# Optimization experiments

Measured on AMD Instinct MI355X. Metric: run time of the kernel, lower is better.

The kernel has to match this reference:

```python
"""Two consecutive layers of a bidirectional hybrid encoder trunk with parallel head groups.

Each layer: adaLN-modulated RMSNorm -> one combined input projection whose columns are split among
three head groups (A: grouped-query attention with per-head RMS-normed q/k and 2-D axial rotary over the
token grid; B: differential attention with 1-D rotary; C: bidirectional HGRN2 gated linear recurrence with
state expansion, chunkwise) -> concatenation over head groups -> one output projection -> gated residual add;
then adaLN-modulated RMSNorm -> squared-ReLU MLP -> gated residual add. One final RMSNorm.

Inputs:  x (BATCH, SEQ, D_MODEL) float32, c (BATCH, D_MODEL) float32 conditioning vector, plus weights.
Output:  (BATCH, SEQ, D_MODEL).
"""
import math
import jax, jax.numpy as jnp
from jax import lax
import numpy as np

D_MODEL = 1024
BATCH = 32
SEQ = 2048
DEPTH = 2

HEAD_DIM = 64
GRID_W = 64
Q_BLOCK = 128
ROPE_THETA = 10000.0
EPS = 1e-6
FORGET_FLOOR = 1e-6

A_HEADS = 6
A_KV_HEADS = 2
B_HEADS = 6
B_QK_DIM = HEAD_DIM // 2
C_HEADS = 4
C_KEY_DIM = 64
C_VAL_DIM = 64
C_CHUNK = 64

A_WIDTH = A_HEADS * HEAD_DIM
B_WIDTH = B_HEADS * HEAD_DIM
C_WIDTH = C_HEADS * C_VAL_DIM
MIX_WIDTH = A_WIDTH + B_WIDTH + C_WIDTH

IN_SIZES = [A_HEADS * HEAD_DIM, A_KV_HEADS * HEAD_DIM, A_KV_HEADS * HEAD_DIM,
            B_HEADS * 2 * B_QK_DIM, B_HEADS * 2 * B_QK_DIM, B_HEADS * HEAD_DIM,
            C_HEADS * C_KEY_DIM, C_HEADS * C_KEY_DIM, C_HEADS * C_KEY_DIM,
            C_HEADS * C_VAL_DIM, C_HEADS * C_VAL_DIM]
IN_TOTAL = sum(IN_SIZES)
D_FF = 4 * D_MODEL


def rms_norm(x, gain=None):
    xf = x.astype(jnp.float32)
    y = xf * lax.rsqrt(jnp.mean(xf * xf, axis=-1, keepdims=True) + EPS)
    if gain is not None:
        y = y * gain.astype(jnp.float32)
    return y.astype(x.dtype)


def rope_angles(pos, dim):
    inv = ROPE_THETA ** (-jnp.arange(0, dim, 2, dtype=jnp.float32) / dim)
    return pos.astype(jnp.float32)[:, None] * inv[None, :]


def apply_rope(x, ang):
    shape = (1, ang.shape[0]) + (1,) * (x.ndim - 3) + (ang.shape[1],)
    cos = jnp.cos(ang).reshape(shape)
    sin = jnp.sin(ang).reshape(shape)
    xf = x.astype(jnp.float32)
    x1, x2 = jnp.split(xf, 2, axis=-1)
    out = jnp.concatenate([x1 * cos - x2 * sin, x1 * sin + x2 * cos], axis=-1)
    return out.astype(x.dtype)


def axial_rope(x, ang_row, ang_col):
    half = x.shape[-1] // 2
    return jnp.concatenate([apply_rope(x[..., :half], ang_row), apply_rope(x[..., half:], ang_col)], axis=-1)


def blocked_attention(q, k, v):
    B, S, H, dq = q.shape
    Hkv = k.shape[2]
    G = H // Hkv
    dv = v.shape[-1]
    nb = S // Q_BLOCK
    scale = dq ** -0.5
    qb = q.reshape(B, nb, Q_BLOCK, Hkv, G, dq).transpose(1, 0, 2, 3, 4, 5)

    def one_block(qblk):
        s = jnp.einsum('bqkgd,bskd->bkgqs', qblk, k).astype(jnp.float32) * scale
        p = jax.nn.softmax(s, axis=-1).astype(v.dtype)
        return jnp.einsum('bkgqs,bskd->bqkgd', p, v)

    o = lax.map(one_block, qb)
    return o.transpose(1, 0, 2, 3, 4, 5).reshape(B, S, H, dv)


def hgrn2_chunk_scan(q, logf, k, v):
    B, S, H, dk = q.shape
    dv = v.shape[-1]
    n = S // C_CHUNK

    def to_chunks(a):
        return a.reshape(B, n, C_CHUNK, H, a.shape[-1]).transpose(1, 0, 3, 2, 4)

    mask = jnp.tril(jnp.ones((C_CHUNK, C_CHUNK), dtype=bool))[None, None, :, :, None]

    def step(state, inp):
        qi, gi, ki, vi = inp
        bcum = jnp.cumsum(gi, axis=2)
        diff = bcum[:, :, :, None, :] - bcum[:, :, None, :, :]
        decay = jnp.where(mask, jnp.exp(jnp.where(mask, diff, 0.0)), 0.0)
        scores = jnp.einsum('bhtd,bhtsd,bhsd->bhts', qi, decay, ki)
        o = jnp.einsum('bhts,bhse->bhte', scores, vi) + jnp.einsum('bhtd,bhde->bhte', qi * jnp.exp(bcum), state)
        blast = bcum[:, :, -1:, :]
        new_state = jnp.exp(blast[:, :, 0, :])[..., None] * state + jnp.einsum('bhsd,bhse->bhde', ki * jnp.exp(blast - bcum), vi)
        return new_state, o

    init = jnp.zeros((B, H, dk, dv), jnp.float32)
    _, o = lax.scan(step, init, (to_chunks(q), to_chunks(logf), to_chunks(k), to_chunks(v)))
    return o.transpose(1, 0, 3, 2, 4).reshape(B, S, H, dv)


def mixer_axial_gqa(zq, zk, zv, qk_gains, ang_row, ang_col):
    B, S, _ = zq.shape
    q = rms_norm(zq.reshape(B, S, A_HEADS, HEAD_DIM), qk_gains[0])
    k = rms_norm(zk.reshape(B, S, A_KV_HEADS, HEAD_DIM), qk_gains[1])
    v = zv.reshape(B, S, A_KV_HEADS, HEAD_DIM)
    q = axial_rope(q, ang_row, ang_col)
    k = axial_rope(k, ang_row, ang_col)
    return blocked_attention(q, k, v).reshape(B, S, A_WIDTH)


def mixer_diff_attention(zq, zk, zv, lam_params, subln_gain, lam_init, ang):
    B, S, _ = zq.shape
    q = apply_rope(zq.reshape(B, S, B_HEADS, 2, B_QK_DIM), ang)
    k = apply_rope(zk.reshape(B, S, B_HEADS, 2, B_QK_DIM), ang)
    v = zv.reshape(B, S, B_HEADS, HEAD_DIM)
    lp = lam_params.astype(jnp.float32)
    lam = jnp.exp(jnp.sum(lp[0] * lp[1])) - jnp.exp(jnp.sum(lp[2] * lp[3])) + lam_init
    o1 = blocked_attention(q[:, :, :, 0], k[:, :, :, 0], v)
    o2 = blocked_attention(q[:, :, :, 1], k[:, :, :, 1], v)
    o = o1 - lam.astype(o1.dtype) * o2
    o = rms_norm(o, subln_gain) * (1.0 - lam_init)
    return o.reshape(B, S, B_WIDTH)


def mixer_hgrn2(zq, zf_fwd, zf_bwd, zi, zg, lb, norm_gain):
    B, S, _ = zq.shape

    def heads(a, d):
        return a.reshape(B, S, C_HEADS, d).astype(jnp.float32)

    q = jax.nn.silu(heads(zq, C_KEY_DIM)) * (C_KEY_DIM ** -0.5)
    v = heads(zi, C_VAL_DIM)
    lb = lb.reshape(C_HEADS, C_KEY_DIM)

    def gates(zf):
        zf = heads(zf, C_KEY_DIM)
        f = lb + (1.0 - lb) * jax.nn.sigmoid(zf)
        logf = jnp.log(jnp.maximum(f, FORGET_FLOOR))
        key = (1.0 - lb) * jax.nn.sigmoid(-zf)
        return logf, key

    logf_f, k_f = gates(zf_fwd)
    logf_b, k_b = gates(zf_bwd)
    flip = lambda a: jnp.flip(a, axis=1)
    o_f = hgrn2_chunk_scan(q, logf_f, k_f, v)
    o_b = flip(hgrn2_chunk_scan(flip(q), flip(logf_b), flip(k_b), flip(v)))
    o = rms_norm(o_f + o_b, norm_gain) * jax.nn.silu(heads(zg, C_VAL_DIM))
    return o.reshape(B, S, C_WIDTH).astype(zq.dtype)


def setup_inputs(seed: int = 0) -> dict:
    key = jax.random.key(seed)
    ks = jax.random.split(key, 14)
    nrm = jax.random.normal
    f32 = jnp.float32
    return {
        "x": nrm(ks[0], (BATCH, SEQ, D_MODEL), f32),
        "c": nrm(ks[1], (BATCH, D_MODEL), f32),
        "w_mod": nrm(ks[2], (DEPTH, D_MODEL, 6 * D_MODEL), f32) * (0.5 * D_MODEL ** -0.5),
        "b_mod": nrm(ks[3], (DEPTH, 6 * D_MODEL), f32) * 0.02,
        "w_in": nrm(ks[4], (DEPTH, D_MODEL, IN_TOTAL), f32) * (D_MODEL ** -0.5),
        "a_qk_norm": 1.0 + 0.02 * nrm(ks[5], (DEPTH, 2, HEAD_DIM), f32),
        "diff_lambda": 0.1 * nrm(ks[6], (DEPTH, 4, B_QK_DIM), f32),
        "diff_subln": 1.0 + 0.02 * nrm(ks[7], (DEPTH, HEAD_DIM), f32),
        "hgrn_lower_bounds": 0.1 * nrm(ks[8], (DEPTH, C_HEADS * C_KEY_DIM), f32),
        "hgrn_norm": 1.0 + 0.02 * nrm(ks[9], (DEPTH, C_VAL_DIM), f32),
        "w_out": nrm(ks[10], (DEPTH, MIX_WIDTH, D_MODEL), f32) * (MIX_WIDTH ** -0.5),
        "w_ff1": nrm(ks[11], (DEPTH, D_MODEL, D_FF), f32) * (D_MODEL ** -0.5),
        "w_ff2": nrm(ks[12], (DEPTH, D_FF, D_MODEL), f32) * (D_FF ** -0.5),
        "final_norm": 1.0 + 0.02 * nrm(ks[13], (D_MODEL,), f32),
    }


def reference(x, c, w_mod, b_mod, w_in, a_qk_norm, diff_lambda, diff_subln, hgrn_lower_bounds, hgrn_norm, w_out, w_ff1, w_ff2, final_norm):
    S = x.shape[1]
    rows = S // GRID_W
    t = jnp.arange(S)
    row = jnp.repeat(jnp.arange(rows), GRID_W)
    col = jnp.tile(jnp.arange(GRID_W), rows)
    ang_row = rope_angles(row, HEAD_DIM // 2)
    ang_col = rope_angles(col, HEAD_DIM // 2)
    ang_1d = rope_angles(t, B_QK_DIM)

    lbp = jax.nn.softmax(hgrn_lower_bounds.astype(jnp.float32), axis=0)
    lbs = jnp.clip(jnp.cumsum(lbp, axis=0) - lbp[0:1], 0.0, 1.0)

    split_idx = [int(i) for i in np.cumsum(IN_SIZES)[:-1]]
    cond = jax.nn.silu(c)
    for l in range(DEPTH):
        mod = cond @ w_mod[l] + b_mod[l]
        sh1, sc1, g1, sh2, sc2, g2 = [m[:, None, :] for m in jnp.split(mod, 6, axis=-1)]

        h = rms_norm(x) * (1.0 + sc1) + sh1
        z = h @ w_in[l]
        aq, ak, av, bq, bk, bv, cq, cff, cfb, ci, cg = jnp.split(z, split_idx, axis=-1)
        o_a = mixer_axial_gqa(aq, ak, av, a_qk_norm[l], ang_row, ang_col)
        lam_init = 0.8 - 0.6 * math.exp(-0.3 * l)
        o_b = mixer_diff_attention(bq, bk, bv, diff_lambda[l], diff_subln[l], lam_init, ang_1d)
        o_c = mixer_hgrn2(cq, cff, cfb, ci, cg, lbs[l], hgrn_norm[l])
        x = x + g1 * (jnp.concatenate([o_a, o_b, o_c], axis=-1) @ w_out[l])

        h = rms_norm(x) * (1.0 + sc2) + sh2
        x = x + g2 * (jnp.square(jax.nn.relu(h @ w_ff1[l])) @ w_ff2[l])
    return rms_norm(x, final_norm)
```

## Files before the change

kernel.hip:

```cpp
#include <hip/hip_runtime.h>
#include <hip/hip_cooperative_groups.h>
#include <hip/hip_bf16.h>
#include <cstdio>
#include <cstdint>
#include <cmath>
namespace cg = cooperative_groups;
namespace pg8 {
#define PG8_LAS __attribute__((address_space(3)))
typedef unsigned short bf16_t;
typedef short bf16x8 __attribute__((ext_vector_type(8)));
typedef float f32x4 __attribute__((ext_vector_type(4)));
typedef unsigned u32x4 __attribute__((ext_vector_type(4)));
constexpr int BM = 256, BK = 64, HALF = 128, HTB = HALF * BK * 2  , STAGE_BYTES = 8 * HTB, NXCD = 8, WGM = 8;

__host__ __device__ __forceinline__ int lds_byte(int r, int c) { const int st = (r >> 4) * 2 + (c >> 5), rr = r & 15, cc = c & 31, ob = rr * 64 + cc * 2; return st * 1024 + (ob ^ (((ob >> 9) & 1) << 5)); }
__host__ __device__ __forceinline__ void stage_rc(int b, int& R, int& C) { const int st = b / 1024, sb = b % 1024, swz = sb ^ (((sb >> 9) & 1) << 5); R = (st >> 1) * 16 + swz / 64; C = (st & 1) * 32 + (swz % 64) / 2; }
__host__ __device__ __forceinline__ int perm32(int rho) { const int n = rho >> 4, i = rho & 15; return 8 * (i >> 2) + 4 * n + (i & 3); }

struct Unit { int pm, pn; };
struct Gemm { const bf16_t* A; const bf16_t* Bt; int M, N, K; };

struct StaticOrder {
    int nM, nN, nwg, G, c;
    __host__ __device__ void init(int M, int N, int G_, int c_) { nM = M / BM; nN = N / BM; nwg = nM * nN; G = G_; c = c_; }
// ... 465 lines not shown
        v4u o; o.x = pkbf(s[0 * 33], s[1 * 33]); o.y = pkbf(s[2 * 33], s[3 * 33]); o.z = pkbf(s[4 * 33], s[5 * 33]); o.w = pkbf(s[6 * 33], s[7 * 33]);
        *(v4u*)(WT + (size_t)(n0 + n) * K + k0 + 8 * c) = o; }
    asm volatile("s_waitcnt lgkmcnt(0)" ::: "memory");
}

__device__ __forceinline__ void phase_prologue(const Params& p, LAS unsigned char* lds, int tid, int lane, int wave) {
    const int G = gridDim.x;
    float* MOD = (float*)(p.ws + WS_MOD);
    LAS float* SC = (LAS float*)lds;
    for (int u = blockIdx.x; u < 2 * (NMOD / 64); u += G) {
        const int l = u / (NMOD / 64), cg0 = (u % (NMOD / 64)) * 64;
        for (int i = tid; i < BATCH * DM; i += NTHR) { const float cv = p.c[i]; SC[i] = cv * sigmoidf_(cv); }
        __syncthreads();
        float acc[32];
#pragma unroll
        for (int b = 0; b < 32; ++b) acc[b] = 0.f;
        const float* wp = p.w_mod + ((size_t)l * DM + wave * 128) * NMOD + cg0 + lane;
        for (int k4 = 0; k4 < 128; k4 += 4) {
            const float w0 = wp[(size_t)(k4 + 0) * NMOD], w1 = wp[(size_t)(k4 + 1) * NMOD], w2 = wp[(size_t)(k4 + 2) * NMOD], w3 = wp[(size_t)(k4 + 3) * NMOD];
#pragma unroll
            for (int b = 0; b < 32; ++b) { const f32x4 s = *(const LAS f32x4*)(SC + b * DM + wave * 128 + k4); acc[b] += s[0] * w0 + s[1] * w1 + s[2] * w2 + s[3] * w3; }
        }
        __syncthreads();
        LAS float* RED = (LAS float*)lds;
#pragma unroll
        for (int b = 0; b < 32; ++b) RED[(wave * 32 + b) * 64 + lane] = acc[b];
        __syncthreads();
#pragma unroll
        for (int bb = 0; bb < 4; ++bb) { const int b = wave * 4 + bb; float s = 0.f;
#pragma unroll
            for (int w = 0; w < 8; ++w) s += RED[(w * 32 + b) * 64 + lane];
            MOD[((size_t)l * BATCH + b) * NMOD + cg0 + lane] = s + p.b_mod[l * NMOD + cg0 + lane]; }
        __syncthreads();
    }
    {
        float* ROPE = (float*)(p.ws + WS_ROPE);
        for (int i = blockIdx.x * NTHR + tid; i < 2048 * 16; i += G * NTHR) {
            const int pos = i >> 4, j = i & 15;
            const double inv = exp2(-(double)j * (13.287712379549449 / 16.0));
            const double rev = (double)pos * inv * 0.15915494309189535;
            const float fr = (float)(rev - floor(rev));
            ROPE[2 * i] = __builtin_amdgcn_cosf(fr); ROPE[2 * i + 1] = __builtin_amdgcn_sinf(fr);
        }
    }
    {
        LAS float* scr = (LAS float*)(lds + wave * 16384);
        const int gw = blockIdx.x * NWAVES + wave, NGW = G * NWAVES;
        constexpr int I_IN = (DM / 64) * (NIN / 32), I_OUT = (DM / 64) * (DM / 32), I_F1 = (DM / 64) * (DFF / 32), I_F2 = (DFF / 64) * (DM / 32);
        constexpr int PER_L = I_IN + I_OUT + I_F1 + I_F2;
        for (int it = gw; it < 2 * PER_L; it += NGW) {
            const int l = it / PER_L; int r = it % PER_L;
            if (r < I_IN) { p0_transpose_item(p.w_in + (size_t)l * DM * NIN, DM, NIN, (bfu*)(p.ws + WS_WIN) + (size_t)l * NIN * DM, scr, r, lane); continue; } r -= I_IN;
            if (r < I_OUT) { p0_transpose_item(p.w_out + (size_t)l * DM * DM, DM, DM, (bfu*)(p.ws + WS_WOUT) + (size_t)l * DM * DM, scr, r, lane); continue; } r -= I_OUT;
            if (r < I_F1) { p0_transpose_item(p.w_ff1 + (size_t)l * DM * DFF, DM, DFF, (bfu*)(p.ws + WS_WFF1) + (size_t)l * DFF * DM, scr, r, lane); continue; } r -= I_F1;
            p0_transpose_item(p.w_ff2 + (size_t)l * DFF * DM, DFF, DM, (bfu*)(p.ws + WS_WFF2) + (size_t)l * DM * DFF, scr, r, lane);
        }
    }
}

__device__ __forceinline__ void phase_modnorm(const float* xin, const float* modl  , int off_sh, int off_sc, bfu* HN, int lane, int wave) {
    const int gw = blockIdx.x * NWAVES + wave, NGW = gridDim.x * NWAVES;
    for (int m = gw; m < M; m += NGW) {
        const f32x4* xr = (const f32x4*)(xin + (size_t)m * DM) + lane;
        const float* mb = modl + (size_t)(m >> 11) * NMOD;
        f32x4 v[4]; float s = 0.f;
#pragma unroll
        for (int j = 0; j < 4; ++j) { v[j] = xr[64 * j]; s += (v[j][0] * v[j][0] + v[j][1] * v[j][1]) + (v[j][2] * v[j][2] + v[j][3] * v[j][3]); }
        const float rs = rsqrtf(wave_sum(s) * (1.f / DM) + 1e-6f);
        unsigned long long* o8 = (unsigned long long*)(HN + (size_t)m * DM) + lane;
#pragma unroll
        for (int j = 0; j < 4; ++j) { const f32x4 sc = *((const f32x4*)(mb + off_sc) + lane + 64 * j), sh = *((const f32x4*)(mb + off_sh) + lane + 64 * j);
            const f32x4 y = v[j] * rs * (sc + 1.0f) + sh;
            o8[64 * j] = (unsigned long long)pkbf(y[0], y[1]) | ((unsigned long long)pkbf(y[2], y[3]) << 32); }
    }
}
__device__ __forceinline__ void phase_finalnorm(float* x, const float* gain, int lane, int wave) {
    const int gw = blockIdx.x * NWAVES + wave, NGW = gridDim.x * NWAVES;
    for (int m = gw; m < M; m += NGW) {
        f32x4* xr = (f32x4*)(x + (size_t)m * DM) + lane;
        f32x4 v[4]; float s = 0.f;
#pragma unroll
        for (int j = 0; j < 4; ++j) { v[j] = xr[64 * j]; s += (v[j][0] * v[j][0] + v[j][1] * v[j][1]) + (v[j][2] * v[j][2] + v[j][3] * v[j][3]); }
        const float rs = rsqrtf(wave_sum(s) * (1.f / DM) + 1e-6f);
#pragma unroll
        for (int j = 0; j < 4; ++j) { const f32x4 g = *((const f32x4*)gain + lane + 64 * j); xr[64 * j] = v[j] * rs * g; }
    }
}

__device__ __forceinline__ void unpack8(const v4u r, float (&v)[8]) {
#pragma unroll
    for (int i = 0; i < 4; ++i) { v[2 * i] = __uint_as_float(r[i] << 16); v[2 * i + 1] = __uint_as_float(r[i] & 0xffff0000u); }
}
__device__ __forceinline__ v4u pack8(const float (&v)[8]) { v4u o; o[0] = pkbf(v[0], v[1]); o[1] = pkbf(v[2], v[3]); o[2] = pkbf(v[4], v[5]); o[3] = pkbf(v[6], v[7]); return o; }
__device__ __forceinline__ void rope8(float (&v)[8], const float* tab, bool second) {
    float pv[8];
#pragma unroll
    for (int k = 0; k < 8; ++k) pv[k] = __shfl_xor(v[k], 2);
#pragma unroll
    for (int k4 = 0; k4 < 4; ++k4) { const f32x4 cs = *(const f32x4*)(tab + 4 * k4);
        const int k = 2 * k4;
        v[k] = second ? v[k] * cs[0] + pv[k] * cs[1] : v[k] * cs[0] - pv[k] * cs[1];
        v[k + 1] = second ? v[k + 1] * cs[2] + pv[k + 1] * cs[3] : v[k + 1] * cs[2] - pv[k + 1] * cs[3]; }
}
__device__ __forceinline__ void phase_post(const Params& p, int l, int lane, int wave) {
    const bfu* Z = (const bfu*)(p.ws + WS_Z); const float* ROPE = (const float*)(p.ws + WS_ROPE);
    bfu* QA = (bfu*)(p.ws + WS_QA); bfu* KA = (bfu*)(p.ws + WS_KA); bfu* QB = (bfu*)(p.ws + WS_QB); bfu* KB = (bfu*)(p.ws + WS_KB);
    const float C2A = 0.125f * attn_body::LOG2E, C2B = 0.17677669529663687f * attn_body::LOG2E;
    const int gw = blockIdx.x * NWAVES + wave, NGW = gridDim.x * NWAVES;
    for (int m = gw; m < M; m += NGW) {
        const int s = m & 2047, prow = s >> 6, pcol = s & 63;
        const bfu* zr = Z + (size_t)m * NIN;
        {
            const int head = lane >> 3, ch = lane & 7;
            float v[8]; unpack8(*(const v4u*)(zr + head * 64 + ch * 8), v);
            float ss = 0.f;
#pragma unroll
            for (int k = 0; k < 8; ++k) ss += v[k] * v[k];
            ss += __shfl_xor(ss, 1); ss += __shfl_xor(ss, 2); ss += __shfl_xor(ss, 4);
            const float rs = rsqrtf(ss * (1.f / 64.f) + 1e-6f);
            const float* gp = p.a_qk_norm + l * 128 + (head < 6 ? 0 : 64) + ch * 8;
            const f32x4 g0 = *(const f32x4*)gp, g1 = *(const f32x4*)(gp + 4);
#pragma unroll
            for (int k = 0; k < 4; ++k) { v[k] *= rs * g0[k]; v[k + 4] *= rs * g1[k]; }
            const int pos = (ch & 4) ? pcol : prow;
            rope8(v, ROPE + (pos * 16 + 8 * (ch & 1)) * 2, (ch & 2) != 0);
            if (head < 6) {
#pragma unroll
                for (int k = 0; k < 8; ++k) v[k] *= C2A;
                *(v4u*)(QA + (size_t)m * 384 + head * 64 + ch * 8) = pack8(v);
            } else *(v4u*)(KA + (size_t)m * 128 + (head - 6) * 64 + ch * 8) = pack8(v);
        }
        {
            const bool act = lane < 48; const int ln = act ? lane : lane - 48;
            const int hc = ln >> 2, ch = ln & 3;
            const float* tab = ROPE + (s * 16 + 8 * (ch & 1)) * 2;
            float v[8]; unpack8(*(const v4u*)(zr + 640 + hc * 32 + ch * 8), v);
            rope8(v, tab, (ch & 2) != 0);
#pragma unroll
            for (int k = 0; k < 8; ++k) v[k] *= C2B;
            if (act) { const int comp = hc & 1; bfu* qd = QB + (size_t)m * 768 + hc * 64;
                *(v4u*)(qd + comp * 32 + ch * 8) = pack8(v); *(v4u*)(qd + (1 - comp) * 32 + ch * 8) = (v4u){0u, 0u, 0u, 0u}; }
            unpack8(*(const v4u*)(zr + 1024 + hc * 32 + ch * 8), v);
            rope8(v, tab, (ch & 2) != 0);
            if (act) *(v4u*)(KB + (size_t)m * 384 + hc * 32 + ch * 8) = pack8(v);
        }
    }
}
namespace hg {
constexpr int PB = 144;
constexpr int QE = 0, QC = 9216, KV = 18432, KLT = 55296, VT = 64512, ST = 73728, PP = 82944, TOT = 92160, AA = 94208, OO = 94464, LDS_BYTES = OO + 64 * 68 * 4;
static_assert(LDS_BYTES <= LDS_TOTAL, "hgrn lds");
#define HG_MFMA(a, b, c) __builtin_amdgcn_mfma_f32_16x16x32_bf16(a, b, c, 0, 0, 0)
#define HG_LD8(off) (*(const LAS bf16x8*)(L + (off)))
__device__ __forceinline__ void hgrn_unit(LAS unsigned char* L, const Params& p, int layer, int b, int h) {
    int tid_ = threadIdx.x; asm volatile("" : "+v"(tid_));
    const int tid = tid_, lane = tid & 63, g = __builtin_amdgcn_readfirstlane(tid >> 6), fr = lane & 15, fq = lane >> 4;
    const bfu* Z = (const bfu*)(p.ws + WS_Z); float* OF = (float*)(p.ws + WS_OF); bfu* MIX = (bfu*)(p.ws + WS_MIX);
    const int d = lane;
    float lb = 0.f;
    if (layer == 1) { const float b0 = p.hgrn_lb[h * 64 + d], b1 = p.hgrn_lb[256 + h * 64 + d]; lb = fminf(fmaxf(1.0f / (1.0f + __expf(b0 - b1)), 0.f), 1.f); }
    const float oml = 1.0f - lb;
    const int I = g >> 1, jh = g & 1;
    const float* gain = p.hgrn_norm + layer * 64;
    for (int dir = 0; dir < 2; ++dir) {
        __syncthreads();
        for (int i = tid; i < 64 * PB / 4; i += NTHR) ((LAS unsigned*)(L + ST))[i] = 0u;
        f32x4 Sreg[2]; Sreg[0] = (f32x4){0.f, 0.f, 0.f, 0.f}; Sreg[1] = Sreg[0];
        const int fcol = (dir ? 2304 : 2048) + h * 64 + d;
        for (int c = 0; c < 32; ++c) {
            const int tb = dir ? (2047 - 64 * c) : 64 * c, ts = dir ? -1 : 1;
            float bl[8], qv[8], kk[8]; unsigned short vb[8]; float run = 0.f;
#pragma unroll
            for (int j = 0; j < 8; ++j) {
                const size_t row = (size_t)b * SEQ + (tb + ts * (8 * g + j));
                const bfu* zr = Z + row * NIN;
                const float zq = bf2f(zr[1792 + h * 64 + d]); float zf = bf2f(zr[fcol]); vb[j] = zr[2560 + h * 64 + d];
                zf = fminf(fmaxf(zf, -30.f), 30.f);
                const float e = __expf(-zf), sig = 1.0f / (1.0f + e), sgn = e * sig;
                const float f = lb + oml * sig;
                run += __logf(fmaxf(f, 1e-6f)); bl[j] = run; kk[j] = oml * sgn;
                qv[j] = zq * sigmoidf_(zq) * 0.125f;
            }
            ((LAS float*)(L + TOT))[g * 64 + d] = run;
            __syncthreads();
            float prefix = 0.f, R0 = 0.f, R1 = 0.f, R2 = 0.f, R3 = 0.f, blast;
            { float pp = 0.f;
#pragma unroll
              for (int g2 = 0; g2 < 8; ++g2) { if (g2 == g) prefix = pp; if (g2 == 2) R1 = pp; if (g2 == 4) R2 = pp; if (g2 == 6) R3 = pp; pp += ((const LAS float*)(L + TOT))[g2 * 64 + d]; }
              blast = pp; }
            const float RI = I == 0 ? R0 : (I == 1 ? R1 : (I == 2 ? R2 : R3));
            unsigned klp[4], vp[4];
#pragma unroll
            for (int j = 0; j < 8; ++j) {
                const int t = 8 * g + j; const float bc = prefix + bl[j];
                *(LAS unsigned short*)(L + QE + t * PB + d * 2) = f2bf1(qv[j] * __expf(bc - RI));
                *(LAS unsigned short*)(L + QC + t * PB + d * 2) = f2bf1(qv[j] * __expf(bc));
                if (I <= 0) *(LAS unsigned short*)(L + KV + 0 * 9216 + t * PB + d * 2) = f2bf1(kk[j] * __expf(fminf(R0 - bc, 80.f)));
                if (I <= 1) *(LAS unsigned short*)(L + KV + 1 * 9216 + t * PB + d * 2) = f2bf1(kk[j] * __expf(fminf(R1 - bc, 80.f)));
                if (I <= 2) *(LAS unsigned short*)(L + KV + 2 * 9216 + t * PB + d * 2) = f2bf1(kk[j] * __expf(fminf(R2 - bc, 80.f)));
                *(LAS unsigned short*)(L + KV + 3 * 9216 + t * PB + d * 2) = f2bf1(kk[j] * __expf(fminf(R3 - bc, 80.f)));
                bl[j] = kk[j] * __expf(blast - bc);
            }
#pragma unroll
            for (int j = 0; j < 4; ++j) { klp[j] = pkbf(bl[2 * j], bl[2 * j + 1]); vp[j] = (unsigned)vb[2 * j] | ((unsigned)vb[2 * j + 1] << 16); }
            *(LAS v4u*)(L + KLT + d * PB + g * 16) = (v4u){klp[0], klp[1], klp[2], klp[3]};
            *(LAS v4u*)(L + VT + d * PB + g * 16) = (v4u){vp[0], vp[1], vp[2], vp[3]};
            if (g == 0) ((LAS float*)(L + AA))[d] = __expf(blast);
            __syncthreads();
#pragma unroll
            for (int jj = 0; jj < 2; ++jj) { const int Jb = 2 * jh + jj;
                f32x4 acc = (f32x4){0.f, 0.f, 0.f, 0.f};
                if (Jb <= I) {
#pragma unroll
                    for (int k2 = 0; k2 < 2; ++k2) acc = HG_MFMA(HG_LD8(QE + (16 * I + fr) * PB + (k2 * 32 + 8 * fq) * 2), HG_LD8(KV + I * 9216 + (16 * Jb + fr) * PB + (k2 * 32 + 8 * fq) * 2), acc);
                }
#pragma unroll
                for (int i = 0; i < 4; ++i) { const float val = (Jb < I || (Jb == I && fr <= 4 * fq + i)) ? acc[i] : 0.f;
                    *(LAS unsigned short*)(L + PP + (16 * I + 4 * fq + i) * PB + (16 * Jb + fr) * 2) = f2bf1(val); }
            }
            __syncthreads();
            const f32x4 a4 = *(const LAS f32x4*)(L + AA + (16 * I + 4 * fq) * 4);
#pragma unroll
            for (int nn = 0; nn < 2; ++nn) { const int n = 2 * jh + nn;
                f32x4 acc = (f32x4){0.f, 0.f, 0.f, 0.f};
#pragma unroll
                for (int k2 = 0; k2 < 2; ++k2) acc = HG_MFMA(HG_LD8(PP + (16 * I + fr) * PB + (k2 * 32 + 8 * fq) * 2), HG_LD8(VT + (16 * n + fr) * PB + (k2 * 32 + 8 * fq) * 2), acc);
#pragma unroll
                for (int k2 = 0; k2 < 2; ++k2) acc = HG_MFMA(HG_LD8(QC + (16 * I + fr) * PB + (k2 * 32 + 8 * fq) * 2), HG_LD8(ST + (16 * n + fr) * PB + (k2 * 32 + 8 * fq) * 2), acc);
#pragma unroll
                for (int i = 0; i < 4; ++i) ((LAS float*)(L + OO))[(16 * I + 4 * fq + i) * 68 + 16 * n + fr] = acc[i];
                f32x4 sr = Sreg[nn] * a4;
#pragma unroll
                for (int k2 = 0; k2 < 2; ++k2) sr = HG_MFMA(HG_LD8(KLT + (16 * I + fr) * PB + (k2 * 32 + 8 * fq) * 2), HG_LD8(VT + (16 * n + fr) * PB + (k2 * 32 + 8 * fq) * 2), sr);
                Sreg[nn] = sr;
            }
            __syncthreads();
#pragma unroll
            for (int nn = 0; nn < 2; ++nn) { const int n = 2 * jh + nn;
                *(LAS v2u*)(L + ST + (16 * n + fr) * PB + (16 * I + 4 * fq) * 2) = (v2u){pkbf(Sreg[nn][0], Sreg[nn][1]), pkbf(Sreg[nn][2], Sreg[nn][3])}; }
            {
                const int t = tid >> 3, j8 = tid & 7;
                const f32x4 o0 = *(const LAS f32x4*)(L + OO + (t * 68 + 8 * j8) * 4), o1 = *(const LAS f32x4*)(L + OO + (t * 68 + 8 * j8 + 4) * 4);
                const size_t row = (size_t)b * SEQ + (tb + ts * t);
                float* ofp = OF + row * 256 + h * 64 + 8 * j8;
                if (dir == 0) { *(f32x4*)ofp = o0; *(f32x4*)(ofp + 4) = o1; }
                else {
                    float sv[8];
#pragma unroll
                    for (int k = 0; k < 4; ++k) { const unsigned long long w = __hip_atomic_load((const unsigned long long*)ofp + k, __ATOMIC_RELAXED, __HIP_MEMORY_SCOPE_AGENT);
                        sv[2 * k] = __uint_as_float((unsigned)w); sv[2 * k + 1] = __uint_as_float((unsigned)(w >> 32)); }
#pragma unroll
                    for (int k = 0; k < 4; ++k) { sv[k] += o0[k]; sv[k + 4] += o1[k]; }
                    float ss = 0.f;
#pragma unroll
                    for (int k = 0; k < 8; ++k) ss += sv[k] * sv[k];
                    ss += __shfl_xor(ss, 1); ss += __shfl_xor(ss, 2); ss += __shfl_xor(ss, 4);
                    const float rs = rsqrtf(ss * (1.f / 64.f) + 1e-6f);
                    float zg[8]; unpack8(*(const v4u*)(Z + row * NIN + 2816 + h * 64 + 8 * j8), zg);
                    const f32x4 g0 = *(const f32x4*)(gain + 8 * j8), g1 = *(const f32x4*)(gain + 8 * j8 + 4);
#pragma unroll
                    for (int k = 0; k < 4; ++k) { sv[k] = sv[k] * rs * g0[k] * (zg[k] * sigmoidf_(zg[k])); sv[k + 4] = sv[k + 4] * rs * g1[k] * (zg[k + 4] * sigmoidf_(zg[k + 4])); }
                    *(v4u*)(MIX + row * DM + 768 + h * 64 + 8 * j8) = pack8(sv);
                }
            }
        }
    }
    __syncthreads();
}
#undef HG_MFMA
#undef HG_LD8
}
__device__ __forceinline__ void phase_mixer(const Params& p, int l, LAS unsigned char* lds, unsigned* ctr) {
    using attn_body::bf16;
    int tid = threadIdx.x; asm volatile("" : "+v"(tid));
    const bf16* Z = (const bf16*)(p.ws + WS_Z); bf16* MIX = (bf16*)(p.ws + WS_MIX);
    const bf16* QA = (const bf16*)(p.ws + WS_QA); const bf16* KA = (const bf16*)(p.ws + WS_KA); const bf16* QB = (const bf16*)(p.ws + WS_QB); const bf16* KB = (const bf16*)(p.ws + WS_KB);
    float lam;
    { const float* lp = p.diff_lambda + l * 128; float s1 = 0.f, s2 = 0.f;
      for (int i = 0; i < 32; ++i) { s1 += lp[i] * lp[32 + i]; s2 += lp[64 + i] * lp[96 + i]; }
      const float lam_init = (l == 0) ? 0.2f : (0.8f - 0.6f * 0.7408182206817179f);
      lam = expf(s1) - expf(s2) + lam_init; }
    const float lam_init = (l == 0) ? 0.2f : (0.8f - 0.6f * 0.7408182206817179f);
    constexpr int N_H = BATCH * 4, N_B = BATCH * 6 * 8, N_A = BATCH * 6 * 8, N_ITEMS = N_H + N_B + N_A;
    LAS int* nxt = (LAS int*)(lds + LDS_TOTAL - 16);
    int item = blockIdx.x;
    while (item < N_ITEMS) {
        if (item < N_H) hg::hgrn_unit(lds, p, l, item >> 2, item & 3);
        else {
            attn_body::AttnJob J;
            if (item < N_H + N_B) { const int u = item - N_H, b = u / 48, h = (u % 48) >> 3, qb = u & 7; const size_t r0 = (size_t)b * SEQ, rq = r0 + qb * 256;
                J.Q = QB + rq * 768 + h * 128; J.qp = 768; J.K = KB + r0 * 384 + h * 64; J.kp = 384; J.V = Z + r0 * NIN + 1408 + h * 64; J.vp = NIN;
                J.O = MIX + rq * DM + 384 + h * 64; J.op = DM; J.npass = 2; J.lam = lam; J.gain = p.diff_subln + l * 64; J.oscale = 1.0f - lam_init; }
            else { const int u = item - N_H - N_B, b = u / 48, r = u % 48, kvh = r / 24, gq = (r % 24) >> 3, qb = r & 7, head = kvh * 3 + gq; const size_t r0 = (size_t)b * SEQ, rq = r0 + qb * 256;
                J.Q = QA + rq * 384 + head * 64; J.qp = 384; J.K = KA + r0 * 128 + kvh * 64; J.kp = 128; J.V = Z + r0 * NIN + 512 + kvh * 64; J.vp = NIN;
                J.O = MIX + rq * DM + head * 64; J.op = DM; J.npass = 1; J.lam = 0.f; J.gain = p.diff_subln; J.oscale = 1.f; }
            attn_body::attn_unit<8>(J, (char*)lds);
        }
        if (tid == 0) *nxt = (int)atomicAdd(ctr, 1u) + (int)gridDim.x;
        __syncthreads();
        item = *nxt;
        __syncthreads();
    }
}

typedef const __attribute__((address_space(4))) Params* KParams;
__device__ __forceinline__ Params ldp() {
#if defined(__HIP_DEVICE_COMPILE__)
    KParams k = (KParams)__builtin_amdgcn_kernarg_segment_ptr(); asm volatile("" : "+s"(k)); Params r;
    r.x = k->x; r.c = k->c; r.w_mod = k->w_mod; r.b_mod = k->b_mod; r.w_in = k->w_in; r.a_qk_norm = k->a_qk_norm; r.diff_lambda = k->diff_lambda; r.diff_subln = k->diff_subln; r.hgrn_lb = k->hgrn_lb;
    r.hgrn_norm = k->hgrn_norm; r.w_out = k->w_out; r.w_ff1 = k->w_ff1; r.w_ff2 = k->w_ff2; r.final_norm = k->final_norm; r.out = k->out; r.ws = k->ws; return r;
#else
    return Params{};
#endif
}
__global__ void __launch_bounds__(NTHR, 2) fwd_megakernel(Params p_unused) {
    extern __shared__ __attribute__((aligned(16))) unsigned char lds_raw[];
    LAS unsigned char* lds = (LAS unsigned char*)lds_raw;
    cg::grid_group grid = cg::this_grid();
    { int tid = threadIdx.x; asm volatile("" : "+v"(tid)); const int lane = tid & 63, wave = __builtin_amdgcn_readfirstlane(tid >> 6);
      const Params p = ldp(); phase_prologue(p, lds, tid, lane, wave); }
    grid.sync();
#pragma unroll 1
    for (int l = 0; l < 2; ++l) {
        { int tid = threadIdx.x; asm volatile("" : "+v"(tid)); const int lane = tid & 63, wave = __builtin_amdgcn_readfirstlane(tid >> 6);
          const Params p = ldp(); phase_modnorm((l == 0) ? p.x : p.out, (const float*)(p.ws + WS_MOD) + (size_t)l * BATCH * NMOD, 0, 1024, (bfu*)(p.ws + WS_HN), lane, wave); }
        grid.sync();
        {
            const Params p = ldp();
            pg8::Gemm g{(const bfu*)(p.ws + WS_HN), (const bfu*)(p.ws + WS_WIN) + (size_t)l * NIN * DM, M, NIN, DM}; pg8::StaticOrder S; S.init(M, NIN, (int)gridDim.x, (int)blockIdx.x);
            pg8::EpiBf16<0> E{(bfu*)(p.ws + WS_Z), NIN};
            pg8::gemm_phase<pg8::EpiBf16<0>, pg8::StaticOrder, PG8_ALIGN, PG8_SP2>(lds, g, S, E);
        }
        grid.sync();
        { int tid = threadIdx.x; asm volatile("" : "+v"(tid)); const int lane = tid & 63, wave = __builtin_amdgcn_readfirstlane(tid >> 6);
          const Params p = ldp(); phase_post(p, l, lane, wave); }
        grid.sync();
        { const Params p = ldp(); phase_mixer(p, l, lds, (unsigned*)(p.ws + WS_CTL) + 64 * l); }
        grid.sync();
        {
            const Params p = ldp();
            pg8::Gemm g{(const bfu*)(p.ws + WS_MIX), (const bfu*)(p.ws + WS_WOUT) + (size_t)l * DM * DM, M, DM, DM}; pg8::StaticOrder S; S.init(M, DM, (int)gridDim.x, (int)blockIdx.x);
            pg8::EpiResGate E{(l == 0) ? p.x : p.out, p.out, (const float*)(p.ws + WS_MOD) + (size_t)l * BATCH * NMOD + 2048};
            pg8::gemm_phase<pg8::EpiResGate, pg8::StaticOrder, PG8_ALIGN, PG8_SP2>(lds, g, S, E);
        }
        grid.sync();
        { int tid = threadIdx.x; asm volatile("" : "+v"(tid)); const int lane = tid & 63, wave = __builtin_amdgcn_readfirstlane(tid >> 6);
          const Params p = ldp(); phase_modnorm(p.out, (const float*)(p.ws + WS_MOD) + (size_t)l * BATCH * NMOD, 3072, 4096, (bfu*)(p.ws + WS_HN), lane, wave); }
        grid.sync();
        {
            const Params p = ldp();
            pg8::Gemm g{(const bfu*)(p.ws + WS_HN), (const bfu*)(p.ws + WS_WFF1) + (size_t)l * DFF * DM, M, DFF, DM}; pg8::StaticOrder S; S.init(M, DFF, (int)gridDim.x, (int)blockIdx.x);
            pg8::EpiBf16<2> E{(bfu*)(p.ws + WS_HID), DFF};
            pg8::gemm_phase<pg8::EpiBf16<2>, pg8::StaticOrder, PG8_ALIGN, PG8_SP2>(lds, g, S, E);
        }
        grid.sync();
        {
            const Params p = ldp();
            pg8::Gemm g{(const bfu*)(p.ws + WS_HID), (const bfu*)(p.ws + WS_WFF2) + (size_t)l * DM * DFF, M, DM, DFF}; pg8::StaticOrder S; S.init(M, DM, (int)gridDim.x, (int)blockIdx.x);
            pg8::EpiResGate E{p.out, p.out, (const float*)(p.ws + WS_MOD) + (size_t)l * BATCH * NMOD + 5120};
            pg8::gemm_phase<pg8::EpiResGate, pg8::StaticOrder, PG8_ALIGN, PG8_SP2>(lds, g, S, E);
        }
        grid.sync();
    }
    { int tid = threadIdx.x; asm volatile("" : "+v"(tid)); const int lane = tid & 63, wave = __builtin_amdgcn_readfirstlane(tid >> 6);
      const Params p = ldp(); phase_finalnorm(p.out, p.final_norm, lane, wave); }
}

extern "C" void kernel_launch(void* const* d_in, const int* in_sizes, int n_in, void* d_out, int out_size, void* d_ws, size_t ws_size, hipStream_t stream) {
    static int grid = 0;
    if (grid == 0) {
        if (n_in != 14 || in_sizes[0] != M * DM || out_size != M * DM || ws_size < WS_END) { fprintf(stderr, "kernel_launch: unexpected shapes (n_in %d in0 %d out %d ws %zu)\n", n_in, n_in > 0 ? in_sizes[0] : -1, out_size, ws_size); grid = -1; return; }
        int dev = 0, cus = 0, per_cu = 0;
        hipGetDevice(&dev); hipDeviceGetAttribute(&cus, hipDeviceAttributeMultiprocessorCount, dev);
        if (hipFuncSetAttribute((const void*)fwd_megakernel, hipFuncAttributeMaxDynamicSharedMemorySize, LDS_TOTAL) != hipSuccess) { fprintf(stderr, "kernel_launch: hipFuncSetAttribute failed\n"); grid = -1; return; }
        if (hipOccupancyMaxActiveBlocksPerMultiprocessor(&per_cu, (const void*)fwd_megakernel, NTHR, LDS_TOTAL) != hipSuccess || per_cu < 1) { fprintf(stderr, "kernel_launch: occupancy query says %d\n", per_cu); per_cu = 1; }
        (void)hipGetLastError();
        grid = cus * 1;
        (void)per_cu;
    }
    if (grid < 0) return;
    hipMemsetAsync((char*)d_ws + WS_CTL, 0, CTL_ZERO_BYTES, stream);
    Params p{};
    p.x = (const float*)d_in[0]; p.c = (const float*)d_in[1]; p.w_mod = (const float*)d_in[2]; p.b_mod = (const float*)d_in[3]; p.w_in = (const float*)d_in[4];
    p.a_qk_norm = (const float*)d_in[5]; p.diff_lambda = (const float*)d_in[6]; p.diff_subln = (const float*)d_in[7]; p.hgrn_lb = (const float*)d_in[8]; p.hgrn_norm = (const float*)d_in[9];
    p.w_out = (const float*)d_in[10]; p.w_ff1 = (const float*)d_in[11]; p.w_ff2 = (const float*)d_in[12]; p.final_norm = (const float*)d_in[13];
    p.out = (float*)d_out; p.ws = (unsigned char*)d_ws;
    void* args[] = {&p};
    hipError_t e = hipLaunchCooperativeKernel((const void*)fwd_megakernel, dim3(grid), dim3(NTHR), args, LDS_TOTAL, stream);
    if (e != hipSuccess) fprintf(stderr, "cooperative launch failed: %s (grid %d)\n", hipGetErrorString(e), grid);
}
```

Baseline: 6.602 ms.

## Split HGRN2 directions into separate work items with deferred combine stage

Each HGRN2 (batch, head) unit previously ran its forward and backward scans back to back in one block. Now the two directions are independent work items that write to separate fp32 buffers. Trailing combine items wait on a global completion counter, then sum the two directions, apply RMSNorm and the gate, and write the mix output. The scan also prefetches the next chunk's Z rows into registers, uses fast reciprocal sigmoids, and folds the per-block exp factors into a few shared scalars. This doubles the parallelism of the long serial recurrence, at the cost of an extra buffer round trip and a spin-wait barrier that could stall if the counter is not reset between layers.

```diff
diff --git a/kernel.hip b/kernel.hip
--- a/kernel.hip
+++ b/kernel.hip
@@ -641,120 +641,132 @@
 static_assert(LDS_BYTES <= LDS_TOTAL, "hgrn lds");
 #define HG_MFMA(a, b, c) __builtin_amdgcn_mfma_f32_16x16x32_bf16(a, b, c, 0, 0, 0)
 #define HG_LD8(off) (*(const LAS bf16x8*)(L + (off)))
-__device__ __forceinline__ void hgrn_unit(LAS unsigned char* L, const Params& p, int layer, int b, int h) {
+__device__ __forceinline__ void hgrn_scan(LAS unsigned char* L, const Params& p, int layer, int b, int h, int dir) {
     int tid_ = threadIdx.x; asm volatile("" : "+v"(tid_));
     const int tid = tid_, lane = tid & 63, g = __builtin_amdgcn_readfirstlane(tid >> 6), fr = lane & 15, fq = lane >> 4;
-    const bfu* Z = (const bfu*)(p.ws + WS_Z); float* OF = (float*)(p.ws + WS_OF); bfu* MIX = (bfu*)(p.ws + WS_MIX);
+    const bfu* Z = (const bfu*)(p.ws + WS_Z); float* OF = (float*)(p.ws + (dir ? WS_HN : WS_OF));
     const int d = lane;
     float lb = 0.f;
     if (layer == 1) { const float b0 = p.hgrn_lb[h * 64 + d], b1 = p.hgrn_lb[256 + h * 64 + d]; lb = fminf(fmaxf(1.0f / (1.0f + __expf(b0 - b1)), 0.f), 1.f); }
     const float oml = 1.0f - lb;
     const int I = g >> 1, jh = g & 1;
+    for (int i = tid; i < 64 * PB / 4; i += NTHR) ((LAS unsigned*)(L + ST))[i] = 0u;
+    f32x4 Sreg[2]; Sreg[0] = (f32x4){0.f, 0.f, 0.f, 0.f}; Sreg[1] = Sreg[0];
+    const int qcol = 1792 + h * 64 + d, fcol = (dir ? 2304 : 2048) + h * 64 + d, vcol = 2560 + h * 64 + d;
+    const long rstep = dir ? -(long)NIN : (long)NIN;
+    const bfu* zrow = Z + ((size_t)b * SEQ + (dir ? 2047 - 8 * g : 8 * g)) * NIN;
+    unsigned short rq[8], rf[8], rv[8];
+#pragma unroll
+    for (int j = 0; j < 8; ++j) { const bfu* zr = zrow + rstep * j; rq[j] = zr[qcol]; rf[j] = zr[fcol]; rv[j] = zr[vcol]; }
+    for (int c = 0; c < 32; ++c) {
+        float bl[8], qv[8], kk[8]; unsigned short vb[8]; float run = 0.f;
+#pragma unroll
+        for (int j = 0; j < 8; ++j) {
+            const float zq = bf2f(rq[j]); float zf = bf2f(rf[j]); vb[j] = rv[j];
+            zf = fminf(fmaxf(zf, -30.f), 30.f);
+            const float e = __expf(-zf), sig = __builtin_amdgcn_rcpf(1.0f + e);
+            const float f = lb + oml * sig;
+            run += __logf(fmaxf(f, 1e-6f)); bl[j] = run; kk[j] = oml * e * sig;
+            qv[j] = zq * __builtin_amdgcn_rcpf(1.0f + __expf(-zq)) * 0.125f;
+        }
+        ((LAS float*)(L + TOT))[g * 64 + d] = run;
+        if (c < 31) {
+            const bfu* zn = zrow + rstep * 64 * (c + 1);
+#pragma unroll
+            for (int j = 0; j < 8; ++j) { const bfu* zr = zn + rstep * j; rq[j] = zr[qcol]; rf[j] = zr[fcol]; rv[j] = zr[vcol]; }
+        }
+        __syncthreads();
+        float R1 = 0.f, R2 = 0.f, R3 = 0.f, blast, sub = 0.f;
+        { float pp = 0.f;
+#pragma unroll
+          for (int g2 = 0; g2 < 8; ++g2) { const float tv = ((const LAS float*)(L + TOT))[g2 * 64 + d]; if (g2 == 2) R1 = pp; if (g2 == 4) R2 = pp; if (g2 == 6) R3 = pp; if (g2 + 1 == g && jh == 1) sub = tv; pp += tv; }
+          blast = pp; }
+        const float RI = I == 0 ? 0.f : (I == 1 ? R1 : (I == 2 ? R2 : R3));
+        const float EI = __expf(RI), F1 = __expf(R1 - RI), F2 = __expf(R2 - RI), F3 = __expf(R3 - RI), GL = __expf(blast - RI);
+#pragma unroll
+        for (int j = 0; j < 8; ++j) {
+            const int t = 8 * g + j; const float lc = sub + bl[j];
+            const float qe = qv[j] * __expf(lc), kb = kk[j] * __expf(fminf(-lc, 80.f));
+            *(LAS unsigned short*)(L + QE + t * PB + d * 2) = f2bf1(qe);
+            *(LAS unsigned short*)(L + QC + t * PB + d * 2) = f2bf1(qe * EI);
+            if (I == 0) *(LAS unsigned short*)(L + KV + 0 * 9216 + t * PB + d * 2) = f2bf1(kb);
+            if (I <= 1) *(LAS unsigned short*)(L + KV + 1 * 9216 + t * PB + d * 2) = f2bf1(I == 1 ? kb : kb * F1);
+            if (I <= 2) *(LAS unsigned short*)(L + KV + 2 * 9216 + t * PB + d * 2) = f2bf1(I == 2 ? kb : kb * F2);
+            *(LAS unsigned short*)(L + KV + 3 * 9216 + t * PB + d * 2) = f2bf1(I == 3 ? kb : kb * F3);
+            bl[j] = kb * GL;
+        }
+        { unsigned klp[4], vp[4];
+#pragma unroll
+          for (int j = 0; j < 4; ++j) { klp[j] = pkbf(bl[2 * j], bl[2 * j + 1]); vp[j] = (unsigned)vb[2 * j] | ((unsigned)vb[2 * j + 1] << 16); }
+          *(LAS v4u*)(L + KLT + d * PB + g * 16) = (v4u){klp[0], klp[1], klp[2], klp[3]};
+          *(LAS v4u*)(L + VT + d * PB + g * 16) = (v4u){vp[0], vp[1], vp[2], vp[3]}; }
+        if (g == 0) ((LAS float*)(L + AA))[d] = __expf(blast);
+        __syncthreads();
+#pragma unroll
+        for (int jj = 0; jj < 2; ++jj) { const int Jb = 2 * jh + jj;
+            f32x4 acc = (f32x4){0.f, 0.f, 0.f, 0.f};
+            if (Jb <= I) {
+#pragma unroll
+                for (int k2 = 0; k2 < 2; ++k2) acc = HG_MFMA(HG_LD8(QE + (16 * I + fr) * PB + (k2 * 32 + 8 * fq) * 2), HG_LD8(KV + I * 9216 + (16 * Jb + fr) * PB + (k2 * 32 + 8 * fq) * 2), acc);
+            }
+#pragma unroll
+            for (int i = 0; i < 4; ++i) { const float val = (Jb < I || (Jb == I && fr <= 4 * fq + i)) ? acc[i] : 0.f;
+                *(LAS unsigned short*)(L + PP + (16 * I + 4 * fq + i) * PB + (16 * Jb + fr) * 2) = f2bf1(val); }
+        }
+        __syncthreads();
+        const f32x4 a4 = *(const LAS f32x4*)(L + AA + (16 * I + 4 * fq) * 4);
+#pragma unroll
+        for (int nn = 0; nn < 2; ++nn) { const int n = 2 * jh + nn;
+            f32x4 acc = (f32x4){0.f, 0.f, 0.f, 0.f};
+#pragma unroll
+            for (int k2 = 0; k2 < 2; ++k2) acc = HG_MFMA(HG_LD8(PP + (16 * I + fr) * PB + (k2 * 32 + 8 * fq) * 2), HG_LD8(VT + (16 * n + fr) * PB + (k2 * 32 + 8 * fq) * 2), acc);
+#pragma unroll
+            for (int k2 = 0; k2 < 2; ++k2) acc = HG_MFMA(HG_LD8(QC + (16 * I + fr) * PB + (k2 * 32 + 8 * fq) * 2), HG_LD8(ST + (16 * n + fr) * PB + (k2 * 32 + 8 * fq) * 2), acc);
+#pragma unroll
+            for (int i = 0; i < 4; ++i) ((LAS float*)(L + OO))[(16 * I + 4 * fq + i) * 68 + 16 * n + fr] = acc[i];
+            f32x4 sr = Sreg[nn] * a4;
+#pragma unroll
+            for (int k2 = 0; k2 < 2; ++k2) sr = HG_MFMA(HG_LD8(KLT + (16 * I + fr) * PB + (k2 * 32 + 8 * fq) * 2), HG_LD8(VT + (16 * n + fr) * PB + (k2 * 32 + 8 * fq) * 2), sr);
+            Sreg[nn] = sr;
+        }
+        __syncthreads();
+#pragma unroll
+        for (int nn = 0; nn < 2; ++nn) { const int n = 2 * jh + nn;
+            *(LAS v2u*)(L + ST + (16 * n + fr) * PB + (16 * I + 4 * fq) * 2) = (v2u){pkbf(Sreg[nn][0], Sreg[nn][1]), pkbf(Sreg[nn][2], Sreg[nn][3])}; }
+        {
+            const int t = tid >> 3, j8 = tid & 7;
+            const f32x4 o0 = *(const LAS f32x4*)(L + OO + (t * 68 + 8 * j8) * 4), o1 = *(const LAS f32x4*)(L + OO + (t * 68 + 8 * j8 + 4) * 4);
+            const size_t row = (size_t)b * SEQ + (dir ? 2047 - (64 * c + t) : 64 * c + t);
+            float* ofp = OF + row * 256 + h * 64 + 8 * j8;
+            *(f32x4*)ofp = o0; *(f32x4*)(ofp + 4) = o1;
+        }
+    }
+    __threadfence();
+    __syncthreads();
+}
+__device__ __forceinline__ void hgrn_combine(const Params& p, int layer, int it) {
+    int tid = threadIdx.x; asm volatile("" : "+v"(tid));
+    const bfu* Z = (const bfu*)(p.ws + WS_Z); const float* OFf = (const float*)(p.ws + WS_OF); const float* OFb = (const float*)(p.ws + WS_HN); bfu* MIX = (bfu*)(p.ws + WS_MIX);
     const float* gain = p.hgrn_norm + layer * 64;
-    for (int dir = 0; dir < 2; ++dir) {
-        __syncthreads();
-        for (int i = tid; i < 64 * PB / 4; i += NTHR) ((LAS unsigned*)(L + ST))[i] = 0u;
-        f32x4 Sreg[2]; Sreg[0] = (f32x4){0.f, 0.f, 0.f, 0.f}; Sreg[1] = Sreg[0];
-        const int fcol = (dir ? 2304 : 2048) + h * 64 + d;
-        for (int c = 0; c < 32; ++c) {
-            const int tb = dir ? (2047 - 64 * c) : 64 * c, ts = dir ? -1 : 1;
-            float bl[8], qv[8], kk[8]; unsigned short vb[8]; float run = 0.f;
-#pragma unroll
-            for (int j = 0; j < 8; ++j) {
-                const size_t row = (size_t)b * SEQ + (tb + ts * (8 * g + j));
-                const bfu* zr = Z + row * NIN;
-                const float zq = bf2f(zr[1792 + h * 64 + d]); float zf = bf2f(zr[fcol]); vb[j] = zr[2560 + h * 64 + d];
-                zf = fminf(fmaxf(zf, -30.f), 30.f);
-                const float e = __expf(-zf), sig = 1.0f / (1.0f + e), sgn = e * sig;
-                const float f = lb + oml * sig;
-                run += __logf(fmaxf(f, 1e-6f)); bl[j] = run; kk[j] = oml * sgn;
-                qv[j] = zq * sigmoidf_(zq) * 0.125f;
-            }
-            ((LAS float*)(L + TOT))[g * 64 + d] = run;
-            __syncthreads();
-            float prefix = 0.f, R0 = 0.f, R1 = 0.f, R2 = 0.f, R3 = 0.f, blast;
-            { float pp = 0.f;
-#pragma unroll
-              for (int g2 = 0; g2 < 8; ++g2) { if (g2 == g) prefix = pp; if (g2 == 2) R1 = pp; if (g2 == 4) R2 = pp; if (g2 == 6) R3 = pp; pp += ((const LAS float*)(L + TOT))[g2 * 64 + d]; }
-              blast = pp; }
-            const float RI = I == 0 ? R0 : (I == 1 ? R1 : (I == 2 ? R2 : R3));
-            unsigned klp[4], vp[4];
-#pragma unroll
-            for (int j = 0; j < 8; ++j) {
-                const int t = 8 * g + j; const float bc = prefix + bl[j];
-                *(LAS unsigned short*)(L + QE + t * PB + d * 2) = f2bf1(qv[j] * __expf(bc - RI));
-                *(LAS unsigned short*)(L + QC + t * PB + d * 2) = f2bf1(qv[j] * __expf(bc));
-                if (I <= 0) *(LAS unsigned short*)(L + KV + 0 * 9216 + t * PB + d * 2) = f2bf1(kk[j] * __expf(fminf(R0 - bc, 80.f)));
-                if (I <= 1) *(LAS unsigned short*)(L + KV + 1 * 9216 + t * PB + d * 2) = f2bf1(kk[j] * __expf(fminf(R1 - bc, 80.f)));
-                if (I <= 2) *(LAS unsigned short*)(L + KV + 2 * 9216 + t * PB + d * 2) = f2bf1(kk[j] * __expf(fminf(R2 - bc, 80.f)));
-                *(LAS unsigned short*)(L + KV + 3 * 9216 + t * PB + d * 2) = f2bf1(kk[j] * __expf(fminf(R3 - bc, 80.f)));
-                bl[j] = kk[j] * __expf(blast - bc);
-            }
-#pragma unroll
-            for (int j = 0; j < 4; ++j) { klp[j] = pkbf(bl[2 * j], bl[2 * j + 1]); vp[j] = (unsigned)vb[2 * j] | ((unsigned)vb[2 * j + 1] << 16); }
-            *(LAS v4u*)(L + KLT + d * PB + g * 16) = (v4u){klp[0], klp[1], klp[2], klp[3]};
-            *(LAS v4u*)(L + VT + d * PB + g * 16) = (v4u){vp[0], vp[1], vp[2], vp[3]};
-            if (g == 0) ((LAS float*)(L + AA))[d] = __expf(blast);
-            __syncthreads();
-#pragma unroll
-            for (int jj = 0; jj < 2; ++jj) { const int Jb = 2 * jh + jj;
-                f32x4 acc = (f32x4){0.f, 0.f, 0.f, 0.f};
-                if (Jb <= I) {
-#pragma unroll
-                    for (int k2 = 0; k2 < 2; ++k2) acc = HG_MFMA(HG_LD8(QE + (16 * I + fr) * PB + (k2 * 32 + 8 * fq) * 2), HG_LD8(KV + I * 9216 + (16 * Jb + fr) * PB + (k2 * 32 + 8 * fq) * 2), acc);
-                }
-#pragma unroll
-                for (int i = 0; i < 4; ++i) { const float val = (Jb < I || (Jb == I && fr <= 4 * fq + i)) ? acc[i] : 0.f;
-                    *(LAS unsigned short*)(L + PP + (16 * I + 4 * fq + i) * PB + (16 * Jb + fr) * 2) = f2bf1(val); }
-            }
-            __syncthreads();
-            const f32x4 a4 = *(const LAS f32x4*)(L + AA + (16 * I + 4 * fq) * 4);
-#pragma unroll
-            for (int nn = 0; nn < 2; ++nn) { const int n = 2 * jh + nn;
-                f32x4 acc = (f32x4){0.f, 0.f, 0.f, 0.f};
-#pragma unroll
-                for (int k2 = 0; k2 < 2; ++k2) acc = HG_MFMA(HG_LD8(PP + (16 * I + fr) * PB + (k2 * 32 + 8 * fq) * 2), HG_LD8(VT + (16 * n + fr) * PB + (k2 * 32 + 8 * fq) * 2), acc);
-#pragma unroll
-                for (int k2 = 0; k2 < 2; ++k2) acc = HG_MFMA(HG_LD8(QC + (16 * I + fr) * PB + (k2 * 32 + 8 * fq) * 2), HG_LD8(ST + (16 * n + fr) * PB + (k2 * 32 + 8 * fq) * 2), acc);
-#pragma unroll
-                for (int i = 0; i < 4; ++i) ((LAS float*)(L + OO))[(16 * I + 4 * fq + i) * 68 + 16 * n + fr] = acc[i];
-                f32x4 sr = Sreg[nn] * a4;
-#pragma unroll
-                for (int k2 = 0; k2 < 2; ++k2) sr = HG_MFMA(HG_LD8(KLT + (16 * I + fr) * PB + (k2 * 32 + 8 * fq) * 2), HG_LD8(VT + (16 * n + fr) * PB + (k2 * 32 + 8 * fq) * 2), sr);
-                Sreg[nn] = sr;
-            }
-            __syncthreads();
-#pragma unroll
-            for (int nn = 0; nn < 2; ++nn) { const int n = 2 * jh + nn;
-                *(LAS v2u*)(L + ST + (16 * n + fr) * PB + (16 * I + 4 * fq) * 2) = (v2u){pkbf(Sreg[nn][0], Sreg[nn][1]), pkbf(Sreg[nn][2], Sreg[nn][3])}; }
-            {
-                const int t = tid >> 3, j8 = tid & 7;
-                const f32x4 o0 = *(const LAS f32x4*)(L + OO + (t * 68 + 8 * j8) * 4), o1 = *(const LAS f32x4*)(L + OO + (t * 68 + 8 * j8 + 4) * 4);
-                const size_t row = (size_t)b * SEQ + (tb + ts * t);
-                float* ofp = OF + row * 256 + h * 64 + 8 * j8;
-                if (dir == 0) { *(f32x4*)ofp = o0; *(f32x4*)(ofp + 4) = o1; }
-                else {
-                    float sv[8];
-#pragma unroll
-                    for (int k = 0; k < 4; ++k) { const unsigned long long w = __hip_atomic_load((const unsigned long long*)ofp + k, __ATOMIC_RELAXED, __HIP_MEMORY_SCOPE_AGENT);
-                        sv[2 * k] = __uint_as_float((unsigned)w); sv[2 * k + 1] = __uint_as_float((unsigned)(w >> 32)); }
-#pragma unroll
-                    for (int k = 0; k < 4; ++k) { sv[k] += o0[k]; sv[k + 4] += o1[k]; }
-                    float ss = 0.f;
-#pragma unroll
-                    for (int k = 0; k < 8; ++k) ss += sv[k] * sv[k];
-                    ss += __shfl_xor(ss, 1); ss += __shfl_xor(ss, 2); ss += __shfl_xor(ss, 4);
-                    const float rs = rsqrtf(ss * (1.f / 64.f) + 1e-6f);
-                    float zg[8]; unpack8(*(const v4u*)(Z + row * NIN + 2816 + h * 64 + 8 * j8), zg);
-                    const f32x4 g0 = *(const f32x4*)(gain + 8 * j8), g1 = *(const f32x4*)(gain + 8 * j8 + 4);
-#pragma unroll
-                    for (int k = 0; k < 4; ++k) { sv[k] = sv[k] * rs * g0[k] * (zg[k] * sigmoidf_(zg[k])); sv[k + 4] = sv[k + 4] * rs * g1[k] * (zg[k + 4] * sigmoidf_(zg[k + 4])); }
-                    *(v4u*)(MIX + row * DM + 768 + h * 64 + 8 * j8) = pack8(sv);
-                }
-            }
-        }
-    }
-    __syncthreads();
+#pragma unroll 2
+    for (int k = 0; k < 16; ++k) {
+        const int idx = tid + NTHR * k, r = idx >> 5, cgp = idx & 31; const size_t row = (size_t)it * 256 + r; const int col = 8 * cgp;
+        const unsigned long long* pf = (const unsigned long long*)(OFf + row * 256 + col); const unsigned long long* pb = (const unsigned long long*)(OFb + row * 256 + col);
+        float sv[8];
+#pragma unroll
+        for (int q = 0; q < 4; ++q) { const unsigned long long wf = __hip_atomic_load(pf + q, __ATOMIC_RELAXED, __HIP_MEMORY_SCOPE_AGENT), wb = __hip_atomic_load(pb + q, __ATOMIC_RELAXED, __HIP_MEMORY_SCOPE_AGENT);
+            sv[2 * q] = __uint_as_float((unsigned)wf) + __uint_as_float((unsigned)wb); sv[2 * q + 1] = __uint_as_float((unsigned)(wf >> 32)) + __uint_as_float((unsigned)(wb >> 32)); }
+        float ss = 0.f;
+#pragma unroll
+        for (int q = 0; q < 8; ++q) ss += sv[q] * sv[q];
+        ss += __shfl_xor(ss, 1); ss += __shfl_xor(ss, 2); ss += __shfl_xor(ss, 4);
+        const float rs = rsqrtf(ss * (1.f / 64.f) + 1e-6f);
+        float zg[8]; unpack8(*(const v4u*)(Z + row * NIN + 2816 + col), zg);
+        const f32x4 g0 = *(const f32x4*)(gain + (col & 63)), g1 = *(const f32x4*)(gain + (col & 63) + 4);
+#pragma unroll
+        for (int q = 0; q < 4; ++q) { sv[q] = sv[q] * rs * g0[q] * (zg[q] * sigmoidf_(zg[q])); sv[q + 4] = sv[q + 4] * rs * g1[q] * (zg[q + 4] * sigmoidf_(zg[q + 4])); }
+        *(v4u*)(MIX + row * DM + 768 + col) = pack8(sv);
+    }
 }
 #undef HG_MFMA
 #undef HG_LD8
@@ -770,12 +782,20 @@
       const float lam_init = (l == 0) ? 0.2f : (0.8f - 0.6f * 0.7408182206817179f);
       lam = expf(s1) - expf(s2) + lam_init; }
     const float lam_init = (l == 0) ? 0.2f : (0.8f - 0.6f * 0.7408182206817179f);
-    constexpr int N_H = BATCH * 4, N_B = BATCH * 6 * 8, N_A = BATCH * 6 * 8, N_ITEMS = N_H + N_B + N_A;
+    constexpr int N_H = BATCH * 4 * 2, N_B = BATCH * 6 * 8, N_A = BATCH * 6 * 8, N_C = M / 256, N_ITEMS = N_H + N_B + N_A + N_C;
     LAS int* nxt = (LAS int*)(lds + LDS_TOTAL - 16);
+    unsigned* hdone = ctr + 16;
     int item = blockIdx.x;
     while (item < N_ITEMS) {
-        if (item < N_H) hg::hgrn_unit(lds, p, l, item >> 2, item & 3);
-        else {
+        if (item < N_H) {
+            hg::hgrn_scan(lds, p, l, item >> 3, (item >> 1) & 3, item & 1);
+            if (tid == 0) __hip_atomic_fetch_add(hdone, 1u, __ATOMIC_RELEASE, __HIP_MEMORY_SCOPE_AGENT);
+        } else if (item >= N_H + N_B + N_A) {
+            if (tid == 0) { unsigned sp = 0; while (__hip_atomic_load(hdone, __ATOMIC_RELAXED, __HIP_MEMORY_SCOPE_AGENT) < (unsigned)N_H && ++sp < (1u << 24)) __builtin_amdgcn_s_sleep(8);
+                __builtin_amdgcn_fence(__ATOMIC_ACQUIRE, "agent"); }
+            __syncthreads();
+            hg::hgrn_combine(p, l, item - (N_H + N_B + N_A));
+        } else {
             attn_body::AttnJob J;
             if (item < N_H + N_B) { const int u = item - N_H, b = u / 48, h = (u % 48) >> 3, qb = u & 7; const size_t r0 = (size_t)b * SEQ, rq = r0 + qb * 256;
                 J.Q = QB + rq * 768 + h * 128; J.qp = 768; J.K = KB + r0 * 384 + h * 64; J.kp = 384; J.V = Z + r0 * NIN + 1408 + h * 64; J.vp = NIN;
```

Result: no change. 6.563 ms (-0.6%).
